# Kernel tuning notes

Hardware: AMD Instinct MI355X
Metric: run time of the kernel (lower is better)

## Reference

```python
"""Hybrid macaron decoder layer (Hymba-style parallel head groups).

Per layer:
  x = x + 1/2 * SwiGLU_1(RMSNorm(x))
  h = RMSNorm(x); [A | B] = split(h @ W_in)
      A: dilated sliding-window softmax attention with ALiBi, LongNet mixture of
         (window, dilation) = (128,1), (512,4), (2048,16), merged by softmax denominators
      B: chunked gated DeltaNet with short causal conv on q/k/v, per-head decay,
         output gated RMSNorm
  x = x + W_out @ concat(A_out, B_out)
  x = x + 1/2 * SwiGLU_2(RMSNorm(x))
final RMSNorm.

Inputs: x (BATCH, SEQ, D_MODEL) float32; per-layer weights stacked on a leading DEPTH axis.
Output: (BATCH, SEQ, D_MODEL).
"""
import jax
import jax.numpy as jnp
from jax import lax
import numpy as np

D_MODEL = 1024
BATCH = 4
SEQ = 4096
DEPTH = 1

ATTN_HEADS = 8
ATTN_HEAD_DIM = 64
ATTN_WIDTH = ATTN_HEADS * ATTN_HEAD_DIM
DILATED_PATTERNS = ((128, 1), (512, 4), (2048, 16))
ATTN_BLOCK = 128
DN_HEADS = 4
DN_HEAD_DIM = 128
DN_WIDTH = DN_HEADS * DN_HEAD_DIM
DN_CHUNK = 64
CONV_WIDTH = 4
MIX_WIDTH = ATTN_WIDTH + DN_WIDTH
IN_SECTIONS = (ATTN_WIDTH, ATTN_WIDTH, ATTN_WIDTH, DN_WIDTH, DN_WIDTH, DN_WIDTH, DN_HEADS, DN_HEADS, DN_WIDTH)
IN_COLS = sum(IN_SECTIONS)
D_FF = 2816
NORM_EPS = 1e-6
L2_EPS = 1e-6
INIT_NOISE = 0.02


def rms_norm(x, gain):
    xf = x.astype(jnp.float32)
    y = xf * lax.rsqrt(jnp.mean(xf * xf, axis=-1, keepdims=True) + NORM_EPS)
    return (y * gain.astype(jnp.float32)).astype(x.dtype)


def swiglu(h, w_gate, w_up, w_down):
    return (jax.nn.silu(h @ w_gate) * (h @ w_up)) @ w_down


def alibi_slopes(n_heads):
    return jnp.asarray(np.array([2.0 ** (-8.0 * (i + 1) / n_heads) for i in range(n_heads)], dtype=np.float32))


def dilated_window_attention(q, k, v, slopes, window, dilation):
    """Causal dilated sliding window: query t attends to t - j*dilation, j = 0..window/dilation.

    q, k, v: (B, S, H, Dh) float32. Keys are gathered by stride: the sequence is split into
    `dilation` residue classes, inside each a plain banded window of window/dilation steps.
    Returns normalised output (B,S,H,Dh), row max (B,S,H), softmax denominator (B,S,H).
    """
    B, S, H, Dh = q.shape
    L = S // dilation
    W = window // dilation
    nb = -(-L // ATTN_BLOCK)
    Lp = nb * ATTN_BLOCK

    def residues(t):
        return t.reshape(B, L, dilation, H, Dh).transpose(0, 2, 3, 1, 4).reshape(B * dilation, H, L, Dh)

    qr = jnp.pad(residues(q), ((0, 0), (0, 0), (0, Lp - L), (0, 0))).reshape(B * dilation, H, nb, ATTN_BLOCK, Dh)

    def band(t):
        t = jnp.pad(residues(t), ((0, 0), (0, 0), (ATTN_BLOCK, Lp - L), (0, 0)))
        t = t.reshape(B * dilation, H, nb + 1, ATTN_BLOCK, Dh)
        return jnp.concatenate([t[:, :, :-1], t[:, :, 1:]], axis=3)

    kb, vb = band(k), band(v)
    s = jnp.einsum('zhnqd,zhnkd->zhnqk', qr, kb) * (Dh ** -0.5)
    qi = jnp.arange(ATTN_BLOCK)[:, None]
    kj = jnp.arange(2 * ATTN_BLOCK)[None, :]
    steps = qi + ATTN_BLOCK - kj
    key_idx = jnp.arange(nb)[:, None, None] * ATTN_BLOCK + kj - ATTN_BLOCK
    valid = (steps >= 0) & (steps <= W) & (key_idx >= 0)
    bias = -slopes[:, None, None, None] * (steps * dilation).astype(jnp.float32)
    s = jnp.where(valid, s + bias, -jnp.inf)
    m = jnp.max(s, axis=-1)
    p = jnp.exp(s - m[..., None])
    l = jnp.sum(p, axis=-1)
    o = jnp.einsum('zhnqk,zhnkd->zhnqd', p, vb) / l[..., None]

    def back(t):
        extra = t.shape[4:]
        t = t.reshape(B, dilation, H, Lp, *extra)[:, :, :, :L]
        perm = (0, 3, 1, 2) + tuple(range(4, 4 + len(extra)))
        return t.transpose(perm).reshape(B, S, H, *extra)

    return back(o), back(m), back(l)


def dilated_attention(q, k, v):
    """LongNet mixture of dilations: outputs weighted by their softmax denominators."""
    slopes = alibi_slopes(q.shape[2])
    outs, maxes, denoms = [], [], []
    for window, dilation in DILATED_PATTERNS:
        o, m, l = dilated_window_attention(q, k, v, slopes, window, dilation)
        outs.append(o)
        maxes.append(m)
        denoms.append(l)
    m_all = jnp.stack(maxes)
    wts = jnp.stack(denoms) * jnp.exp(m_all - jnp.max(m_all, axis=0, keepdims=True))
    return jnp.einsum('pbsh,pbshd->bshd', wts, jnp.stack(outs)) / jnp.sum(wts, axis=0)[..., None]


def gated_delta_rule(q, k, v, beta, g):
    """Chunked gated delta rule, S_t = a_t S_{t-1}(I - b_t k_t k_t^T) + b_t v_t k_t^T, o_t = S_t q_t.

    q, k: (B,S,H,Dk) unit-norm; v: (B,S,H,Dv); beta, g: (B,S,H), g = log a_t <= 0. All float32.
    """
    B, S, H, Dk = q.shape
    Dv = v.shape[-1]
    C = DN_CHUNK
    N = S // C

    def chunks(t):
        return jnp.moveaxis(t.reshape(B, N, C, H, *t.shape[3:]), 3, 1)

    q = chunks(q) * (Dk ** -0.5)
    k, v, beta = chunks(k), chunks(v), chunks(beta)
    g = jnp.cumsum(chunks(g), axis=-1)
    causal = jnp.tril(jnp.ones((C, C), dtype=bool))
    strict = jnp.tril(jnp.ones((C, C), dtype=bool), k=-1)
    decay = jnp.exp(jnp.where(causal, g[..., :, None] - g[..., None, :], -jnp.inf))
    k_beta = k * beta[..., None]
    a_mat = jnp.where(strict, jnp.einsum('bhnck,bhnjk->bhncj', k_beta, k) * decay, 0.0)
    eye = jnp.eye(C, dtype=q.dtype)
    rhs = jnp.concatenate([v * beta[..., None], k_beta * jnp.exp(g)[..., None]], axis=-1)
    sol = lax.linalg.triangular_solve(eye + a_mat, rhs, left_side=True, lower=True)
    u, w = sol[..., :Dv], sol[..., Dv:]
    attn_intra = jnp.where(causal, jnp.einsum('bhnck,bhnjk->bhncj', q, k) * decay, 0.0)

    def step(state, xs):
        q_n, k_n, u_n, w_n, g_n, a_n = xs
        v_new = u_n - jnp.einsum('bhck,bhkv->bhcv', w_n, state)
        o_n = (jnp.einsum('bhck,bhkv->bhcv', q_n * jnp.exp(g_n)[..., None], state)
               + jnp.einsum('bhcj,bhjv->bhcv', a_n, v_new))
        g_last = g_n[..., -1]
        k_dec = k_n * jnp.exp(g_last[..., None] - g_n)[..., None]
        state = state * jnp.exp(g_last)[..., None, None] + jnp.einsum('bhck,bhcv->bhkv', k_dec, v_new)
        return state, o_n

    xs = tuple(jnp.moveaxis(t, 2, 0) for t in (q, k, u, w, g, attn_intra))
    state0 = jnp.zeros((B, H, Dk, Dv), q.dtype)
    _, o = lax.scan(step, state0, xs)
    return o.transpose(1, 0, 3, 2, 4).reshape(B, S, H, Dv)


def hybrid_mixer(h, w_in, conv_w, a_log, dt_bias, dn_norm, w_out):
    """h: (B,S,D) normalised input -> (B,S,D) mixed output."""
    B, S, _ = h.shape
    f32 = jnp.float32
    split_points = np.cumsum(IN_SECTIONS)[:-1].tolist()
    aq, ak, av, dq, dk, dv, beta_raw, decay_raw, gate = jnp.split(h @ w_in, split_points, axis=-1)

    def attn_heads(t):
        return t.reshape(B, S, ATTN_HEADS, ATTN_HEAD_DIM).astype(f32)

    attn = dilated_attention(attn_heads(aq), attn_heads(ak), attn_heads(av))
    attn = attn.reshape(B, S, ATTN_WIDTH).astype(h.dtype)

    qkv = jnp.concatenate([dq, dk, dv], axis=-1)
    qkv_pad = jnp.pad(qkv, ((0, 0), (CONV_WIDTH - 1, 0), (0, 0)))
    conv = qkv_pad[:, 0:S] * conv_w[0]
    for j in range(1, CONV_WIDTH):
        conv = conv + qkv_pad[:, j:j + S] * conv_w[j]
    dq, dk, dv = jnp.split(jax.nn.silu(conv).astype(f32), 3, axis=-1)

    def dn_heads(t):
        return t.reshape(B, S, DN_HEADS, DN_HEAD_DIM)

    def l2n(t):
        return t * lax.rsqrt(jnp.sum(t * t, axis=-1, keepdims=True) + L2_EPS)

    beta = jax.nn.sigmoid(beta_raw.astype(f32))
    g = -jnp.exp(a_log.astype(f32)) * jax.nn.softplus(decay_raw.astype(f32) + dt_bias.astype(f32))
    o = gated_delta_rule(l2n(dn_heads(dq)), l2n(dn_heads(dk)), dn_heads(dv), beta, g)
    o = (o * lax.rsqrt(jnp.mean(o * o, axis=-1, keepdims=True) + NORM_EPS) * dn_norm.astype(f32)
         * jax.nn.silu(dn_heads(gate.astype(f32))))
    dn = o.reshape(B, S, DN_WIDTH).astype(h.dtype)

    return jnp.concatenate([attn, dn], axis=-1) @ w_out


def setup_inputs(seed: int = 0) -> dict:
    key = jax.random.key(seed)
    ks = jax.random.split(key, 17)
    f32 = jnp.float32
    L = DEPTH

    def normal(k, shape, scale):
        return jax.random.normal(k, shape, f32) * scale

    def gain(k, shape):
        return 1.0 + INIT_NOISE * jax.random.normal(k, shape, f32)

    dt = jnp.exp(jax.random.uniform(ks[9], (L, DN_HEADS), f32, float(np.log(1e-3)), float(np.log(1e-1))))
    return {
        "x": normal(ks[0], (BATCH, SEQ, D_MODEL), 1.0),
        "norm_ffn1": gain(ks[1], (L, D_MODEL)),
        "ffn1_gate": normal(ks[2], (L, D_MODEL, D_FF), D_MODEL ** -0.5),
        "ffn1_up": normal(ks[3], (L, D_MODEL, D_FF), D_MODEL ** -0.5),
        "ffn1_down": normal(ks[4], (L, D_FF, D_MODEL), D_FF ** -0.5),
        "norm_mix": gain(ks[5], (L, D_MODEL)),
        "w_in": normal(ks[6], (L, D_MODEL, IN_COLS), D_MODEL ** -0.5),
        "conv_w": normal(ks[7], (L, CONV_WIDTH, 3 * DN_WIDTH), CONV_WIDTH ** -0.5),
        "a_log": jnp.log(jax.random.uniform(ks[8], (L, DN_HEADS), f32, 1.0, 16.0)),
        "dt_bias": dt + jnp.log(-jnp.expm1(-dt)),
        "dn_norm": gain(ks[10], (L, DN_HEAD_DIM)),
        "w_out": normal(ks[11], (L, MIX_WIDTH, D_MODEL), MIX_WIDTH ** -0.5),
        "norm_ffn2": gain(ks[12], (L, D_MODEL)),
        "ffn2_gate": normal(ks[13], (L, D_MODEL, D_FF), D_MODEL ** -0.5),
        "ffn2_up": normal(ks[14], (L, D_MODEL, D_FF), D_MODEL ** -0.5),
        "ffn2_down": normal(ks[15], (L, D_FF, D_MODEL), D_FF ** -0.5),
        "norm_final": gain(ks[16], (D_MODEL,)),
    }


def reference(x, norm_ffn1, ffn1_gate, ffn1_up, ffn1_down, norm_mix, w_in, conv_w, a_log, dt_bias,
              dn_norm, w_out, norm_ffn2, ffn2_gate, ffn2_up, ffn2_down, norm_final):
    for i in range(DEPTH):
        x = x + 0.5 * swiglu(rms_norm(x, norm_ffn1[i]), ffn1_gate[i], ffn1_up[i], ffn1_down[i])
        x = x + hybrid_mixer(rms_norm(x, norm_mix[i]), w_in[i], conv_w[i], a_log[i], dt_bias[i],
                             dn_norm[i], w_out[i])
        x = x + 0.5 * swiglu(rms_norm(x, norm_ffn2[i]), ffn2_gate[i], ffn2_up[i], ffn2_down[i])
    return rms_norm(x, norm_final)
```

## Files before the change

### kernel.hip

```cpp
#include <hip/hip_runtime.h>
#include <hip/hip_cooperative_groups.h>
#include <cstdio>
#include <cstdint>
namespace cg = cooperative_groups;
namespace pg8 {
#define PG8_LAS __attribute__((address_space(3)))
typedef unsigned short bf16_t;
typedef short bf16x8 __attribute__((ext_vector_type(8)));
typedef float f32x4 __attribute__((ext_vector_type(4)));
typedef unsigned u32x4 __attribute__((ext_vector_type(4)));
constexpr int BM = 256, BK = 64, HALF = 128, HTB = HALF * BK * 2  , STAGE_BYTES = 8 * HTB, NXCD = 8, WGM = 8;

__host__ __device__ __forceinline__ int lds_byte(int r, int c) { const int st = (r >> 4) * 2 + (c >> 5), rr = r & 15, cc = c & 31, ob = rr * 64 + cc * 2; return st * 1024 + (ob ^ (((ob >> 9) & 1) << 5)); }
__host__ __device__ __forceinline__ void stage_rc(int b, int& R, int& C) { const int st = b / 1024, sb = b % 1024, swz = sb ^ (((sb >> 9) & 1) << 5); R = (st >> 1) * 16 + swz / 64; C = (st & 1) * 32 + (swz % 64) / 2; }
__host__ __device__ __forceinline__ int perm32(int rho) { const int n = rho >> 4, i = rho & 15; return 8 * (i >> 2) + 4 * n + (i & 3); }

struct Unit { int pm, pn; };
struct Gemm { const bf16_t* A; const bf16_t* Bt; int M, N, K; };

struct StaticOrder {
    int nM, nN, nwg, G, c;
    __host__ __device__ void init(int M, int N, int G_, int c_) { nM = M / BM; nN = N / BM; nwg = nM * nN; G = G_; c = c_; }
    __host__ __device__ bool next(int i, Unit& u) const {
        const long L = (long)i * G + c; if (L >= nwg) return false;
// ... 46 lines not shown
                            unsigned lo = cvt_pk_bf16(v[0], v[1]), hi = cvt_pk_bf16(v[2], v[3]); unsigned long long pk = ((unsigned long long)hi << 32) | lo;
                            *(unsigned long long*)(xb + off + bj * HALF + n * 16) = pk; } }
                if (XB) { ss += __shfl_xor(ss, 16); ss += __shfl_xor(ss, 32); if (fq == 0) SS[(size_t)row * 16 + u.pn * 4 + wc] = ss; }
                asm volatile("" ::: "memory"); }
    }
};
struct EpiProj {
    static constexpr bool PERM = true, AFTER_DRAIN = false;
    bf16_t* Qh; bf16_t* KVh; bf16_t* P2; float* BD; const float* SS;
    __device__ __forceinline__ void operator()(const f32x4 (&acc)[2][2][4][2], const Unit& u, int wr, int wc, int fr, int fq) const {
        const int row0 = u.pm * BM + wr * 64 + fr;
        if (u.pn == 14) {
            if (wc == 0 && fq == 0) {
#pragma unroll
                for (int ai = 0; ai < 2; ++ai)
#pragma unroll
                    for (int m = 0; m < 4; ++m) { const int row = row0 + ai * HALF + m * 16; const float rs = row_rs(SS, row);
                        *(f32x4*)(BD + (size_t)row * 8) = acc[ai][0][m][0] * rs; *(f32x4*)(BD + (size_t)row * 8 + 4) = acc[ai][0][m][1] * rs; }
            }
            return;
        }
#pragma unroll
        for (int ai = 0; ai < 2; ++ai)
#pragma unroll
            for (int m = 0; m < 4; ++m) { const int row = row0 + ai * HALF + m * 16, bb = row >> 12, t = row & 4095; const float rs = row_rs(SS, row);
#pragma unroll
                for (int bj = 0; bj < 2; ++bj) { const int col = u.pn * BM + bj * HALF + wc * 32 + 8 * fq;
                    bf16_t* dst;
                    if (u.pn < 6) { const int sec = col >> 9, hc = col & 511, hh = hc >> 6, d = hc & 63; const size_t rt = (size_t)(bb * 8 + hh) * 4096 + t;
                        dst = (sec == 0) ? Qh + rt * 64 + d : KVh + rt * 128 + (sec - 1) * 64 + d; }
                    else dst = P2 + (size_t)row * 2048 + (col - 1536);
                    const f32x4 v0 = acc[ai][bj][m][0] * rs, v1 = acc[ai][bj][m][1] * rs; u32x4 w;
                    w.x = cvt_pk_bf16(v0[0], v0[1]); w.y = cvt_pk_bf16(v0[2], v0[3]); w.z = cvt_pk_bf16(v1[0], v1[1]); w.w = cvt_pk_bf16(v1[2], v1[3]);
                    *(u32x4*)dst = w; } }
    }
};
struct EpiStoreBf16 {
    static constexpr bool PERM = true, AFTER_DRAIN = false;
    bf16_t* O; int ldc;
    __device__ __forceinline__ void operator()(const f32x4 (&acc)[2][2][4][2], const Unit& u, int wr, int wc, int fr, int fq) const {
        const int row0 = u.pm * BM + wr * 64 + fr; const int col0 = u.pn * BM + wc * 32 + 8 * fq;
#pragma unroll
        for (int ai = 0; ai < 2; ++ai)
#pragma unroll
            for (int m = 0; m < 4; ++m) { bf16_t* rowp = O + (size_t)(row0 + ai * HALF + m * 16) * ldc + col0;
#pragma unroll
                for (int bj = 0; bj < 2; ++bj) { const f32x4 v0 = acc[ai][bj][m][0], v1 = acc[ai][bj][m][1]; u32x4 w;
                    w.x = cvt_pk_bf16(v0[0], v0[1]); w.y = cvt_pk_bf16(v0[2], v0[3]); w.z = cvt_pk_bf16(v1[0], v1[1]); w.w = cvt_pk_bf16(v1[2], v1[3]);
                    *(u32x4*)(rowp + bj * HALF) = w; } }
    }
};
template <class Epi, class Sched, bool ALIGN_EPI = false, bool SP2 = false>
__device__ __forceinline__ void gemm_phase(PG8_LAS unsigned char* lds, const Gemm g, const Sched& S, const Epi& E) {
    const int tid = threadIdx.x, wid = __builtin_amdgcn_readfirstlane(tid >> 6), lane = tid & 63, wr = wid >> 2, wc = wid & 3, fr = lane & 15, fq = lane >> 4;
    const int K = g.K, nt = K / BK;
    unsigned voffA[2], voffB[2];
#pragma unroll
    for (int i = 0; i < 2; ++i) { int R, C; stage_rc(tid * 16 + i * 8192, R, C); const int Rb = Epi::PERM ? ((R & ~31) + perm32(R & 31)) : R;
        voffA[i] = (unsigned)(R * K + C) * 2u; voffB[i] = (unsigned)(Rb * K + C) * 2u; }
    const size_t kstep = (size_t)(BK * 2);
    const size_t hstep = (size_t)HALF * K * 2;
    const size_t tstep = 2 * hstep;
    const unsigned ldsw = (unsigned)wid * 1024u;
    const int aoff = lds_byte(wr * 64 + fr, fq * 8), boff = lds_byte(wc * 32 + fr, fq * 8);
#define PG8_SA(b, h) (((b) * 2 + (h)) * HTB)
#define PG8_SB(b, h) ((4 + (b) * 2 + (h)) * HTB)
#define PG8_STAGE(bufoff, gbase, voff) do { _Pragma("unroll") for (int _i = 0; _i < 2; ++_i) \
        __builtin_amdgcn_global_load_lds((const unsigned*)((const char*)(gbase) + (voff)[_i]), (PG8_LAS unsigned*)(lds + (bufoff) + ldsw + _i * 8192), 16, 0, 0); } while (0)
#define PG8_LDA(dst, b, h) do { _Pragma("unroll") for (int m = 0; m < 4; ++m) _Pragma("unroll") for (int k = 0; k < 2; ++k) dst[m][k] = *(const PG8_LAS bf16x8*)(lds + PG8_SA(b, h) + aoff + m * 2048 + k * 1024); } while (0)
#define PG8_LDB(dst, b, h) do { _Pragma("unroll") for (int n = 0; n < 2; ++n) _Pragma("unroll") for (int k = 0; k < 2; ++k) dst[n][k] = *(const PG8_LAS bf16x8*)(lds + PG8_SB(b, h) + boff + n * 2048 + k * 1024); } while (0)
#define PG8_MMA(ai, bj, At, Bt) do { __builtin_amdgcn_s_setprio(1); _Pragma("unroll") for (int m = 0; m < 4; ++m) _Pragma("unroll") for (int n = 0; n < 2; ++n) _Pragma("unroll") for (int k = 0; k < 2; ++k) \
        acc[ai][bj][m][n] = __builtin_amdgcn_mfma_f32_16x16x32_bf16(Bt[n][k], At[m][k], acc[ai][bj][m][n], 0, 0, 0); __builtin_amdgcn_s_setprio(0); } while (0)
#define PG8_WAIT_V(n) asm volatile("s_waitcnt vmcnt(" #n ")" ::: "memory")
#define PG8_WAIT_L(n) asm volatile("s_waitcnt lgkmcnt(" #n ")" ::: "memory")
#define PG8_BAR __builtin_amdgcn_s_barrier()
#define PG8_SCHED __builtin_amdgcn_sched_barrier(0)
    Unit cur, nxt; int ui = 0;
    if (!S.next(0, cur)) return;
    f32x4 acc[2][2][4][2];
#pragma unroll
    for (int a = 0; a < 2; ++a)
#pragma unroll
        for (int b = 0; b < 2; ++b)
#pragma unroll
            for (int m = 0; m < 4; ++m)
#pragma unroll
                for (int n = 0; n < 2; ++n) acc[a][b][m][n] = (f32x4){0.f, 0.f, 0.f, 0.f};
    bf16x8 At[4][2], B0[2][2], B1[2][2];
    const char* cA = (const char*)g.A + (size_t)cur.pm * tstep; const char* cB = (const char*)g.Bt + (size_t)cur.pn * tstep;
    S.a_ready(cur);
    if constexpr (SP2) {
        PG8_STAGE(PG8_SB(0, 0), cB, voffB); PG8_STAGE(PG8_SB(0, 1), cB + hstep, voffB); PG8_STAGE(PG8_SA(0, 0), cA, voffA); PG8_STAGE(PG8_SA(0, 1), cA + hstep, voffA);
        if (wr == 1) PG8_BAR;
        PG8_WAIT_V(2); PG8_BAR;
        PG8_STAGE(PG8_SB(1, 0), cB + kstep, voffB); PG8_STAGE(PG8_SA(1, 0), cA + kstep, voffA); PG8_STAGE(PG8_SB(1, 1), cB + hstep + kstep, voffB);
        PG8_WAIT_V(6); PG8_BAR;
    } else {
        PG8_STAGE(PG8_SB(0, 0), cB, voffB); PG8_STAGE(PG8_SA(0, 0), cA, voffA); PG8_STAGE(PG8_SB(0, 1), cB + hstep, voffB); PG8_STAGE(PG8_SA(0, 1), cA + hstep, voffA);
        if (wr == 1) PG8_BAR;
        PG8_WAIT_V(4); PG8_BAR;
        PG8_STAGE(PG8_SB(1, 0), cB + kstep, voffB); PG8_STAGE(PG8_SA(1, 0), cA + kstep, voffA); PG8_STAGE(PG8_SB(1, 1), cB + hstep + kstep, voffB);
        PG8_WAIT_V(6); PG8_BAR;
    }
    for (;;) {
        const bool has_next = S.next(ui + 1, nxt);
        const char* nA = has_next ? (const char*)g.A + (size_t)nxt.pm * tstep : cA; const char* nB = has_next ? (const char*)g.Bt + (size_t)nxt.pn * tstep : cB;
        for (int t = 0; t < nt; t += 2) {
// ... 106 lines not shown
struct Args { const float* in[17]; float* out; unsigned char* ws; };

__device__ __forceinline__ void transpose_item(const float* src, int srcN, int srccol0, bf16* dst, int dstK, int dstrow0, int k0, LAS float* scr, int lane, const float* gain = nullptr, int nvalid = 32) {
    const int c4 = (lane & 7) * 4, r0 = lane >> 3;
    f32x4 v[8];
#pragma unroll
    for (int i = 0; i < 8; ++i) v[i] = (c4 < nvalid) ? *(const f32x4*)(src + (size_t)(k0 + r0 + 8 * i) * srcN + srccol0 + c4) : (f32x4){0.f, 0.f, 0.f, 0.f};
    if (gain) {
#pragma unroll
        for (int i = 0; i < 8; ++i) v[i] = v[i] * gain[k0 + r0 + 8 * i]; }
#pragma unroll
    for (int i = 0; i < 8; ++i) { LAS float* p = scr + (r0 + 8 * i) * 33 + c4; p[0] = v[i][0]; p[1] = v[i][1]; p[2] = v[i][2]; p[3] = v[i][3]; }
    LDS_WAIT(); asm volatile("" ::: "memory");
    const int c = lane & 7;
#pragma unroll
    for (int j = 0; j < 4; ++j) { const int n = (lane >> 3) + 8 * j; const LAS float* s = scr + (8 * c) * 33 + n;
        v4u o; o.x = pk2(s[0 * 33], s[1 * 33]); o.y = pk2(s[2 * 33], s[3 * 33]); o.z = pk2(s[4 * 33], s[5 * 33]); o.w = pk2(s[6 * 33], s[7 * 33]);
        *(v4u*)(dst + (size_t)(dstrow0 + n) * dstK + k0 + 8 * c) = o; }
    LDS_WAIT(); asm volatile("" ::: "memory");
}
__device__ __forceinline__ void tr_gu(const float* gate, const float* up, bf16* dst, int r, LAS float* scr, int lane, const float* gain = nullptr) {
    const int nblk = NGU / 32, kb = r / nblk, nb = r % nblk, dstrow0 = nb * 32, pn = dstrow0 >> 8, within = dstrow0 & 255;
    transpose_item(within < 128 ? gate : up, FF, pn * 128 + (within & 127), dst, D, dstrow0, kb * 64, scr, lane, gain);
}
__device__ __forceinline__ void tr_plain(const float* src, int K, int N, bf16* dst, int r, LAS float* scr, int lane) {
    const int nblk = N / 32, kb = r / nblk, nb = r % nblk;
    transpose_item(src, N, nb * 32, dst, K, nb * 32, kb * 64, scr, lane);
}
__device__ __forceinline__ void tr_win(const float* src, bf16* dst, int r, LAS float* scr, int lane, const float* gain) {
    const int nblk = NIN / 32, kb = r / nblk, nb = r % nblk, dstrow0 = nb * 32;
    const int srccol0 = dstrow0 < 3072 ? dstrow0 : (dstrow0 < 3584 ? dstrow0 + 8 : 3072), nvalid = dstrow0 < 3584 ? 32 : (dstrow0 == 3584 ? 8 : 0);
    transpose_item(src, WIN_COLS, srccol0, dst, D, dstrow0, kb * 64, scr, lane, gain, nvalid);
}

__device__ __forceinline__ void rms_row(const float* xrow, const float* gain, int lane, f32x4 (&v)[4]) {
    const f32x4* xr = (const f32x4*)xrow + lane; const f32x4* gr = (const f32x4*)gain + lane;
    float s = 0.f;
#pragma unroll
    for (int j = 0; j < 4; ++j) { v[j] = xr[64 * j]; s += (v[j].x * v[j].x + v[j].y * v[j].y) + (v[j].z * v[j].z + v[j].w * v[j].w); }
    const float rs = 1.0f / sqrtf(wave_sum(s) * (1.f / D) + 1e-6f);
#pragma unroll
    for (int j = 0; j < 4; ++j) { const f32x4 g = gr[64 * j]; v[j] = v[j] * rs * g; }
}
__device__ __forceinline__ void store_row_bf16(bf16* orow, int lane, const f32x4 (&v)[4]) {
    v2u* o8 = (v2u*)orow + lane;
#pragma unroll
    for (int j = 0; j < 4; ++j) { v2u w; w.x = pk2(v[j].x, v[j].y); w.y = pk2(v[j].z, v[j].w); o8[64 * j] = w; }
}

__device__ __forceinline__ int kperm(int x) { return 8 * ((x & 15) >> 2) + 4 * (x >> 4) + (x & 3); }
typedef short bf16x8 __attribute__((ext_vector_type(8)));
typedef __bf16 bf16x2_t __attribute__((ext_vector_type(2)));
__device__ __forceinline__ unsigned cvtpk(float lo, float hi) { f32x2 v = {lo, hi}; bf16x2_t b = __builtin_convertvector(v, bf16x2_t); return __builtin_bit_cast(unsigned, b); }
constexpr int PQ = 0, PK = 17408, PVB = 34816, PKB = 53248, PAS = 71680, PTS = 88320, PMS = 104960, PTB = 121600, PGC = 130816;
__device__ __forceinline__ void dn_prep_item(const Args& a, LAS unsigned char* L8, int ch, int tid, int lane, int wave) {
    unsigned char* ws = a.ws;
    const bf16* PROJ = (const bf16*)(ws + WS_ACT);
    const float* BD = (const float*)(ws + WS_BD);
    const float* conv_w = a.in[7]; const float* a_log = a.in[8]; const float* dt_bias = a.in[9];
    const int bh = ch >> 6, n = ch & 63, b = bh >> 2, h = bh & 3;
    const int tok0 = b * SEQ + n * 64;
    LAS float* As = (LAS float*)(L8 + PAS); LAS float* Ts = (LAS float*)(L8 + PTS); LAS float* Ms = (LAS float*)(L8 + PMS);
    LAS float* gcs = (LAS float*)(L8 + PGC); LAS float* bts = gcs + 64;
    const int jl = lane & 15, kq = lane >> 4;
    unsigned raw[11][3];
#pragma unroll
    for (int i = 0; i < 11; ++i) { const int s = n * 64 + wave * 8 - 3 + i;
#pragma unroll
        for (int sec = 0; sec < 3; ++sec) raw[i][sec] = (s >= 0) ? *(const unsigned*)(PROJ + (size_t)(tok0 + wave * 8 - 3 + i) * P2LD + sec * 512 + h * 128 + 2 * lane) : 0u; }
    if (wave == 0) {
        const int tok = tok0 + lane;
        const float braw = BD[(size_t)tok * 8 + h], draw = BD[(size_t)tok * 8 + 4 + h] + dt_bias[h];
        const float sp = fmaxf(draw, 0.f) + log1pf(__expf(-fabsf(draw)));
        float g = -expf(a_log[h]) * sp;
#pragma unroll
        for (int o = 1; o < 64; o <<= 1) { const float t = __shfl_up(g, o); if (lane >= o) g += t; }
        gcs[lane] = g; bts[lane] = 1.0f / (1.0f + __expf(-braw));
        if (lane == 63) ((float*)(ws + WS_EG))[ch] = expf(g);
    }
    for (int i = tid; i < 64 * 65; i += 512) Ts[i] = 0.f;
    __syncthreads();
    {
        float cw[3][4][2];
#pragma unroll
        for (int sec = 0; sec < 3; ++sec)
#pragma unroll
            for (int j = 0; j < 4; ++j) { const f32x2 w = *(const f32x2*)(conv_w + j * 1536 + sec * 512 + h * 128 + 2 * lane); cw[sec][j][0] = w.x; cw[sec][j][1] = w.y; }
        const float glast = gcs[63];
        bf16* QG = (bf16*)(ws + WS_QG) + (size_t)ch * 8192; bf16* KD = (bf16*)(ws + WS_KD) + (size_t)ch * 8192;
#pragma unroll
        for (int rr = 0; rr < 8; ++rr) {
            const int r = wave * 8 + rr;
            float val[3][2];
#pragma unroll
            for (int sec = 0; sec < 3; ++sec) { float v0 = 0.f, v1 = 0.f;
#pragma unroll
                for (int j = 0; j < 4; ++j) { v0 += bflo(raw[rr + j][sec]) * cw[sec][j][0]; v1 += bfhi(raw[rr + j][sec]) * cw[sec][j][1]; }
                val[sec][0] = v0 / (1.f + __expf(-v0)); val[sec][1] = v1 / (1.f + __expf(-v1)); }
            const float ssq = wave_sum(val[0][0] * val[0][0] + val[0][1] * val[0][1]);
            const float ssk = wave_sum(val[1][0] * val[1][0] + val[1][1] * val[1][1]);
            const float rq = (1.0f / sqrtf(ssq + 1e-6f)) * 0.08838834764831845f, rk = 1.0f / sqrtf(ssk + 1e-6f);
            const float q0 = val[0][0] * rq, q1 = val[0][1] * rq, k0 = val[1][0] * rk, k1 = val[1][1] * rk;
            const float gr = gcs[r], be = bts[r], eq = __expf(gr), ek = __expf(glast - gr), bek = be * eq;
            *(LAS unsigned*)(L8 + PQ + r * 272 + 4 * lane) = cvtpk(q0, q1);
            *(LAS unsigned*)(L8 + PK + r * 272 + 4 * lane) = cvtpk(k0, k1);
            const unsigned vb = cvtpk(val[2][0] * be, val[2][1] * be), kb = cvtpk(k0 * bek, k1 * bek);
            *(LAS bf16*)(L8 + PVB + (2 * lane) * 144 + 2 * r) = (bf16)(vb & 0xffffu); *(LAS bf16*)(L8 + PVB + (2 * lane + 1) * 144 + 2 * r) = (bf16)(vb >> 16);
            *(LAS bf16*)(L8 + PKB + (2 * lane) * 144 + 2 * r) = (bf16)(kb & 0xffffu); *(LAS bf16*)(L8 + PKB + (2 * lane + 1) * 144 + 2 * r) = (bf16)(kb >> 16);
            const int d = 2 * lane;
            *(unsigned*)(QG + r * 128 + (d & 96) + kperm(d & 31)) = cvtpk(q0 * eq, q1 * eq);
            const int tp = (r & 32) + kperm(r & 31); const unsigned kd = cvtpk(k0 * ek, k1 * ek);
            KD[d * 64 + tp] = (bf16)(kd & 0xffffu); KD[(d + 1) * 64 + tp] = (bf16)(kd >> 16);
        }
    }
    __syncthreads();
    {
        bf16* Aout = (bf16*)(ws + WS_A) + (size_t)ch * 4096;
#pragma unroll
        for (int t2 = 0; t2 < 2; ++t2) {
            const int idx = 2 * wave + t2, ct = idx >> 2, jt = idx & 3;
            f32x4 acc1 = {0.f, 0.f, 0.f, 0.f}, acc2 = {0.f, 0.f, 0.f, 0.f};
#pragma unroll
            for (int ks = 0; ks < 4; ++ks) {
                const bf16x8 kc = *(const LAS bf16x8*)(L8 + PK + (16 * ct + jl) * 272 + (32 * ks + 8 * kq) * 2);
                const bf16x8 kj = *(const LAS bf16x8*)(L8 + PK + (16 * jt + jl) * 272 + (32 * ks + 8 * kq) * 2);
                const bf16x8 qc = *(const LAS bf16x8*)(L8 + PQ + (16 * ct + jl) * 272 + (32 * ks + 8 * kq) * 2);
                acc1 = __builtin_amdgcn_mfma_f32_16x16x32_bf16(kc, kj, acc1, 0, 0, 0);
                acc2 = __builtin_amdgcn_mfma_f32_16x16x32_bf16(kj, qc, acc2, 0, 0, 0);
            }
            { const int j = 16 * jt + jl; const float gj = gcs[j];
#pragma unroll
              for (int e = 0; e < 4; ++e) { const int c = 16 * ct + 4 * kq + e; As[c * 65 + j] = (j < c) ? bts[c] * acc1[e] * __expf(gcs[c] - gj) : 0.f; } }
            { const int c = 16 * ct + jl; const float gc_ = gcs[c]; float pv[4];
#pragma unroll
              for (int e = 0; e < 4; ++e) { const int j = 16 * jt + 4 * kq + e; pv[e] = (j <= c) ? acc2[e] * __expf(gc_ - gcs[j]) : 0.f; }
              v2u w; w.x = cvtpk(pv[0], pv[1]); w.y = cvtpk(pv[2], pv[3]);
              *(v2u*)(Aout + c * 64 + 32 * (jt >> 1) + 8 * kq + 4 * (jt & 1)) = w; }
        }
    }
    __syncthreads();
    if (wave == 0) {
        const int bb = lane >> 4, col = lane & 15;
        float xv[16];
#pragma unroll
        for (int c = 0; c < 16; ++c) { float s = (c == col) ? 1.f : 0.f;
#pragma unroll
            for (int j = 0; j < c; ++j) s -= As[(16 * bb + c) * 65 + 16 * bb + j] * xv[j];
            xv[c] = s; }
#pragma unroll
        for (int c = 0; c < 16; ++c) Ts[(16 * bb + c) * 65 + 16 * bb + col] = xv[c];
    }
    __syncthreads();
    {
        const int pr = tid >> 8, i = (tid >> 4) & 15, jj = tid & 15, hb = 32 * pr + 16, lb = 32 * pr;
        float s = 0.f;
#pragma unroll
        for (int k = 0; k < 16; ++k) s += As[(hb + i) * 65 + lb + k] * Ts[(lb + k) * 65 + lb + jj];
        Ms[(hb + i) * 65 + lb + jj] = s;
        __syncthreads();
        float t = 0.f;
#pragma unroll
        for (int k = 0; k < 16; ++k) t += Ts[(hb + i) * 65 + hb + k] * Ms[(hb + k) * 65 + lb + jj];
        Ts[(hb + i) * 65 + lb + jj] = -t;
    }
    __syncthreads();
    {
        const int i = tid >> 4, j0 = (tid & 15) * 2;
        float s0 = 0.f, s1 = 0.f;
#pragma unroll 8
        for (int k = 0; k < 32; ++k) { const float av = As[(32 + i) * 65 + k]; s0 += av * Ts[k * 65 + j0]; s1 += av * Ts[k * 65 + j0 + 1]; }
        Ms[(32 + i) * 65 + j0] = s0; Ms[(32 + i) * 65 + j0 + 1] = s1;
        __syncthreads();
        float t0 = 0.f, t1 = 0.f;
#pragma unroll 8
        for (int k = 0; k < 32; ++k) { const float tv = Ts[(32 + i) * 65 + 32 + k]; t0 += tv * Ms[(32 + k) * 65 + j0]; t1 += tv * Ms[(32 + k) * 65 + j0 + 1]; }
        __syncthreads();
        Ts[(32 + i) * 65 + j0] = -t0; Ts[(32 + i) * 65 + j0 + 1] = -t1;
    }
    __syncthreads();
#pragma unroll
    for (int i = 0; i < 4; ++i) { const int idx2 = tid + 512 * i, r = idx2 >> 5, c = (idx2 & 31) * 2;
        *(LAS unsigned*)(L8 + PTB + r * 144 + 2 * c) = cvtpk(Ts[r * 65 + c], Ts[r * 65 + c + 1]); }
    __syncthreads();
    {
        bf16* U = (bf16*)(ws + WS_U) + (size_t)ch * 8192; bf16* W = (bf16*)(ws + WS_W) + (size_t)ch * 8192;
        const int mt = wave & 3, ntb = 4 * (wave >> 2);
        bf16x8 ta[2];
#pragma unroll
        for (int ks = 0; ks < 2; ++ks) ta[ks] = *(const LAS bf16x8*)(L8 + PTB + (16 * mt + jl) * 144 + (32 * ks + 8 * kq) * 2);
#pragma unroll
        for (int q = 0; q < 4; ++q) { const int nt = ntb + q; f32x4 acc = {0.f, 0.f, 0.f, 0.f};
#pragma unroll
            for (int ks = 0; ks < 2; ++ks) { const bf16x8 vb = *(const LAS bf16x8*)(L8 + PVB + (16 * nt + jl) * 144 + (32 * ks + 8 * kq) * 2);
                acc = __builtin_amdgcn_mfma_f32_16x16x32_bf16(ta[ks], vb, acc, 0, 0, 0); }
            v2u w; w.x = cvtpk(acc[0], acc[1]); w.y = cvtpk(acc[2], acc[3]);
            *(v2u*)(U + (16 * nt + jl) * 64 + 16 * mt + 4 * kq) = w; }
        bf16x8 ka[2];
#pragma unroll
        for (int ks = 0; ks < 2; ++ks) ka[ks] = *(const LAS bf16x8*)(L8 + PKB + (16 * wave + jl) * 144 + (32 * ks + 8 * kq) * 2);
#pragma unroll
        for (int ctile = 0; ctile < 4; ++ctile) { f32x4 acc = {0.f, 0.f, 0.f, 0.f};
#pragma unroll
            for (int ks = 0; ks < 2; ++ks) { const bf16x8 tb = *(const LAS bf16x8*)(L8 + PTB + (16 * ctile + jl) * 144 + (32 * ks + 8 * kq) * 2);
                acc = __builtin_amdgcn_mfma_f32_16x16x32_bf16(ka[ks], tb, acc, 0, 0, 0); }
            v2u w; w.x = cvtpk(-acc[0], -acc[1]); w.y = cvtpk(-acc[2], -acc[3]);
            *(v2u*)(W + (16 * ctile + jl) * 128 + 32 * (wave >> 1) + 8 * kq + 4 * (wave & 1)) = w; }
    }
    __syncthreads();
}

__device__ __forceinline__ bf16x8 pack8(const f32x4& a, const f32x4& b) { v4u w; w.x = cvtpk(a[0], a[1]); w.y = cvtpk(a[2], a[3]); w.z = cvtpk(b[0], b[1]); w.w = cvtpk(b[2], b[3]); return __builtin_bit_cast(bf16x8, w); }
constexpr int SC_W = 0, SC_QG = 17408, SC_KDT = 34816, SC_A = 53248, SC_U = 62464, SC_BUF = 67072;
constexpr int SC_OUT = 2 * SC_BUF;
struct ScanRegs { v4u st[15]; };
__device__ __forceinline__ void sc_load(ScanRegs& R, const unsigned char* ws, int chx, int t, int qtr) {
    const unsigned vo = (unsigned)t * 16u;
    const unsigned char* pw = ws + WS_W + (size_t)chx * 16384; const unsigned char* pq = ws + WS_QG + (size_t)chx * 16384; const unsigned char* pk = ws + WS_KD + (size_t)chx * 16384;
    const unsigned char* pa = ws + WS_A + (size_t)chx * 8192; const unsigned char* pu = ws + WS_U + (size_t)chx * 16384 + qtr * 4096;
#define SC_LDG(k, p) do { R.st[k] = *(const v4u*)(p); __builtin_amdgcn_sched_barrier(0); } while (0)
    __builtin_amdgcn_sched_barrier(0);
    SC_LDG(0, pw + vo); SC_LDG(1, pw + 4096 + vo); SC_LDG(2, pw + 8192 + vo); SC_LDG(3, pw + 12288 + vo);
    SC_LDG(4, pq + vo); SC_LDG(5, pq + 4096 + vo); SC_LDG(6, pq + 8192 + vo); SC_LDG(7, pq + 12288 + vo);
    SC_LDG(8, pk + vo); SC_LDG(9, pk + 4096 + vo); SC_LDG(10, pk + 8192 + vo); SC_LDG(11, pk + 12288 + vo);
    SC_LDG(12, pa + vo); SC_LDG(13, pa + 4096 + vo); SC_LDG(14, pu + vo);
#undef SC_LDG
}
__device__ __forceinline__ void sc_write(const ScanRegs& R, LAS unsigned char* B_, int t) {
    LAS unsigned char* w16 = B_ + (t >> 4) * 272 + (t & 15) * 16;
    LAS unsigned char* k8 = B_ + (t >> 3) * 144 + (t & 7) * 16;
#define SC_STL(k, p) do { *(LAS v4u*)(p) = R.st[k]; __builtin_amdgcn_sched_barrier(0); } while (0)
    __builtin_amdgcn_sched_barrier(0);
    SC_STL(0, w16 + SC_W); SC_STL(1, w16 + SC_W + 16 * 272); SC_STL(2, w16 + SC_W + 32 * 272); SC_STL(3, w16 + SC_W + 48 * 272);
    SC_STL(4, w16 + SC_QG); SC_STL(5, w16 + SC_QG + 16 * 272); SC_STL(6, w16 + SC_QG + 32 * 272); SC_STL(7, w16 + SC_QG + 48 * 272);
    SC_STL(8, k8 + SC_KDT); SC_STL(9, k8 + SC_KDT + 32 * 144); SC_STL(10, k8 + SC_KDT + 64 * 144); SC_STL(11, k8 + SC_KDT + 96 * 144);
    SC_STL(12, k8 + SC_A); SC_STL(13, k8 + SC_A + 32 * 144); SC_STL(14, k8 + SC_U);
// ... 436 lines not shown
```

Baseline: 1.003 ms.

## Restructure DeltaNet chunk prep: wave-local gate scan, padded LDS rows, vectorized triangular solves

```diff
diff --git a/kernel.hip b/kernel.hip
--- a/kernel.hip
+++ b/kernel.hip
@@ -122,7 +122,8 @@
 };
 template <class Epi, class Sched, bool ALIGN_EPI = false, bool SP2 = false>
 __device__ __forceinline__ void gemm_phase(PG8_LAS unsigned char* lds, const Gemm g, const Sched& S, const Epi& E) {
-    const int tid = threadIdx.x, wid = __builtin_amdgcn_readfirstlane(tid >> 6), lane = tid & 63, wr = wid >> 2, wc = wid & 3, fr = lane & 15, fq = lane >> 4;
+    int tid_o = threadIdx.x; asm volatile("" : "+v"(tid_o));
+    const int tid = tid_o, wid = __builtin_amdgcn_readfirstlane(tid >> 6), lane = tid & 63, wr = wid >> 2, wc = wid & 3, fr = lane & 15, fq = lane >> 4;
     const int K = g.K, nt = K / BK;
     unsigned voffA[2], voffB[2];
 #pragma unroll
@@ -335,8 +336,10 @@
 typedef short bf16x8 __attribute__((ext_vector_type(8)));
 typedef __bf16 bf16x2_t __attribute__((ext_vector_type(2)));
 __device__ __forceinline__ unsigned cvtpk(float lo, float hi) { f32x2 v = {lo, hi}; bf16x2_t b = __builtin_convertvector(v, bf16x2_t); return __builtin_bit_cast(unsigned, b); }
-constexpr int PQ = 0, PK = 17408, PVB = 34816, PKB = 53248, PAS = 71680, PTS = 88320, PMS = 104960, PTB = 121600, PGC = 130816;
+constexpr int PP = 68;
+constexpr int PQ = 0, PK = 17408, PVB = 34816, PKB = 53248, PAS = 71680, PTS = 89088, PMS = 106496, PTB = 123904, PGC = 133120;
 __device__ __forceinline__ void dn_prep_item(const Args& a, LAS unsigned char* L8, int ch, int tid, int lane, int wave) {
+    asm volatile("" : "+v"(tid), "+v"(lane));
     unsigned char* ws = a.ws;
     const bf16* PROJ = (const bf16*)(ws + WS_ACT);
     const float* BD = (const float*)(ws + WS_BD);
@@ -351,26 +354,27 @@
     for (int i = 0; i < 11; ++i) { const int s = n * 64 + wave * 8 - 3 + i;
 #pragma unroll
         for (int sec = 0; sec < 3; ++sec) raw[i][sec] = (s >= 0) ? *(const unsigned*)(PROJ + (size_t)(tok0 + wave * 8 - 3 + i) * P2LD + sec * 512 + h * 128 + 2 * lane) : 0u; }
-    if (wave == 0) {
+    float cw[3][4][2];
+#pragma unroll
+    for (int sec = 0; sec < 3; ++sec)
+#pragma unroll
+        for (int j = 0; j < 4; ++j) { const f32x2 w = *(const f32x2*)(conv_w + j * 1536 + sec * 512 + h * 128 + 2 * lane); cw[sec][j][0] = w.x; cw[sec][j][1] = w.y; }
+    float gpre, beta_l;
+    {
         const int tok = tok0 + lane;
         const float braw = BD[(size_t)tok * 8 + h], draw = BD[(size_t)tok * 8 + 4 + h] + dt_bias[h];
         const float sp = fmaxf(draw, 0.f) + log1pf(__expf(-fabsf(draw)));
         float g = -expf(a_log[h]) * sp;
 #pragma unroll
         for (int o = 1; o < 64; o <<= 1) { const float t = __shfl_up(g, o); if (lane >= o) g += t; }
-        gcs[lane] = g; bts[lane] = 1.0f / (1.0f + __expf(-braw));
-        if (lane == 63) ((float*)(ws + WS_EG))[ch] = expf(g);
-    }
-    for (int i = tid; i < 64 * 65; i += 512) Ts[i] = 0.f;
-    __syncthreads();
-    {
-        float cw[3][4][2];
-#pragma unroll
-        for (int sec = 0; sec < 3; ++sec)
-#pragma unroll
-            for (int j = 0; j < 4; ++j) { const f32x2 w = *(const f32x2*)(conv_w + j * 1536 + sec * 512 + h * 128 + 2 * lane); cw[sec][j][0] = w.x; cw[sec][j][1] = w.y; }
-        const float glast = gcs[63];
+        gpre = g; beta_l = 1.0f / (1.0f + __expf(-braw));
+        if (wave == 0) { gcs[lane] = g; bts[lane] = beta_l; if (lane == 63) ((float*)(ws + WS_EG))[ch] = expf(g); }
+    }
+    for (int i = tid; i < 64 * PP; i += 512) Ts[i] = 0.f;
+    {
+        const float glast = __builtin_bit_cast(float, __builtin_amdgcn_readlane(__builtin_bit_cast(int, gpre), 63));
         bf16* QG = (bf16*)(ws + WS_QG) + (size_t)ch * 8192; bf16* KD = (bf16*)(ws + WS_KD) + (size_t)ch * 8192;
+        unsigned vbp[8], kbp[8], kdp[8];
 #pragma unroll
         for (int rr = 0; rr < 8; ++rr) {
             const int r = wave * 8 + rr;
@@ -384,17 +388,25 @@
             const float ssk = wave_sum(val[1][0] * val[1][0] + val[1][1] * val[1][1]);
             const float rq = (1.0f / sqrtf(ssq + 1e-6f)) * 0.08838834764831845f, rk = 1.0f / sqrtf(ssk + 1e-6f);
             const float q0 = val[0][0] * rq, q1 = val[0][1] * rq, k0 = val[1][0] * rk, k1 = val[1][1] * rk;
-            const float gr = gcs[r], be = bts[r], eq = __expf(gr), ek = __expf(glast - gr), bek = be * eq;
+            const float gr = __builtin_bit_cast(float, __builtin_amdgcn_readlane(__builtin_bit_cast(int, gpre), r)), be = __builtin_bit_cast(float, __builtin_amdgcn_readlane(__builtin_bit_cast(int, beta_l), r));
+            const float eq = __expf(gr), ek = __expf(glast - gr), bek = be * eq;
             *(LAS unsigned*)(L8 + PQ + r * 272 + 4 * lane) = cvtpk(q0, q1);
             *(LAS unsigned*)(L8 + PK + r * 272 + 4 * lane) = cvtpk(k0, k1);
-            const unsigned vb = cvtpk(val[2][0] * be, val[2][1] * be), kb = cvtpk(k0 * bek, k1 * bek);
-            *(LAS bf16*)(L8 + PVB + (2 * lane) * 144 + 2 * r) = (bf16)(vb & 0xffffu); *(LAS bf16*)(L8 + PVB + (2 * lane + 1) * 144 + 2 * r) = (bf16)(vb >> 16);
-            *(LAS bf16*)(L8 + PKB + (2 * lane) * 144 + 2 * r) = (bf16)(kb & 0xffffu); *(LAS bf16*)(L8 + PKB + (2 * lane + 1) * 144 + 2 * r) = (bf16)(kb >> 16);
+            vbp[rr] = cvtpk(val[2][0] * be, val[2][1] * be); kbp[rr] = cvtpk(k0 * bek, k1 * bek); kdp[rr] = cvtpk(k0 * ek, k1 * ek);
             const int d = 2 * lane;
             *(unsigned*)(QG + r * 128 + (d & 96) + kperm(d & 31)) = cvtpk(q0 * eq, q1 * eq);
-            const int tp = (r & 32) + kperm(r & 31); const unsigned kd = cvtpk(k0 * ek, k1 * ek);
-            KD[d * 64 + tp] = (bf16)(kd & 0xffffu); KD[(d + 1) * 64 + tp] = (bf16)(kd >> 16);
-        }
+        }
+#define PREP_LO4(p) (v4u){((p)[0] & 0xffffu) | ((p)[1] << 16), ((p)[2] & 0xffffu) | ((p)[3] << 16), ((p)[4] & 0xffffu) | ((p)[5] << 16), ((p)[6] & 0xffffu) | ((p)[7] << 16)}
+#define PREP_HI4(p) (v4u){((p)[0] >> 16) | ((p)[1] & 0xffff0000u), ((p)[2] >> 16) | ((p)[3] & 0xffff0000u), ((p)[4] >> 16) | ((p)[5] & 0xffff0000u), ((p)[6] >> 16) | ((p)[7] & 0xffff0000u)}
+        *(LAS v4u*)(L8 + PVB + (2 * lane) * 144 + 16 * wave) = PREP_LO4(vbp); *(LAS v4u*)(L8 + PVB + (2 * lane + 1) * 144 + 16 * wave) = PREP_HI4(vbp);
+        *(LAS v4u*)(L8 + PKB + (2 * lane) * 144 + 16 * wave) = PREP_LO4(kbp); *(LAS v4u*)(L8 + PKB + (2 * lane + 1) * 144 + 16 * wave) = PREP_HI4(kbp);
+        const int r0 = wave * 8, tpA = (r0 & 32) + kperm(r0 & 31), tpB = (r0 & 32) + kperm((r0 + 4) & 31);
+        const v4u klo = PREP_LO4(kdp), khi = PREP_HI4(kdp);
+        bf16* kd0 = KD + (2 * lane) * 64; bf16* kd1 = KD + (2 * lane + 1) * 64;
+        *(v2u*)(kd0 + tpA) = (v2u){klo.x, klo.y}; *(v2u*)(kd0 + tpB) = (v2u){klo.z, klo.w};
+        *(v2u*)(kd1 + tpA) = (v2u){khi.x, khi.y}; *(v2u*)(kd1 + tpB) = (v2u){khi.z, khi.w};
+#undef PREP_LO4
+#undef PREP_HI4
     }
     __syncthreads();
     {
@@ -413,7 +425,7 @@
             }
             { const int j = 16 * jt + jl; const float gj = gcs[j];
 #pragma unroll
-              for (int e = 0; e < 4; ++e) { const int c = 16 * ct + 4 * kq + e; As[c * 65 + j] = (j < c) ? bts[c] * acc1[e] * __expf(gcs[c] - gj) : 0.f; } }
+              for (int e = 0; e < 4; ++e) { const int c = 16 * ct + 4 * kq + e; As[c * PP + j] = (j < c) ? bts[c] * acc1[e] * __expf(gcs[c] - gj) : 0.f; } }
             { const int c = 16 * ct + jl; const float gc_ = gcs[c]; float pv[4];
 #pragma unroll
               for (int e = 0; e < 4; ++e) { const int j = 16 * jt + 4 * kq + e; pv[e] = (j <= c) ? acc2[e] * __expf(gc_ - gcs[j]) : 0.f; }
@@ -424,46 +436,91 @@
     __syncthreads();
     if (wave == 0) {
         const int bb = lane >> 4, col = lane & 15;
+        const LAS float* Ab = As + (16 * bb) * PP + 16 * bb;
         float xv[16];
-#pragma unroll
-        for (int c = 0; c < 16; ++c) { float s = (c == col) ? 1.f : 0.f;
-#pragma unroll
-            for (int j = 0; j < c; ++j) s -= As[(16 * bb + c) * 65 + 16 * bb + j] * xv[j];
-            xv[c] = s; }
-#pragma unroll
-        for (int c = 0; c < 16; ++c) Ts[(16 * bb + c) * 65 + 16 * bb + col] = xv[c];
+        xv[0] = (col == 0) ? 1.f : 0.f;
+        {
+            f32x4 ar[9][2];
+#pragma unroll
+            for (int c = 1; c <= 8; ++c)
+#pragma unroll
+                for (int q = 0; q < 2; ++q) if (4 * q < c) ar[c][q] = *(const LAS f32x4*)(Ab + c * PP + 4 * q);
+            __builtin_amdgcn_sched_barrier(0);
+#pragma unroll
+            for (int c = 1; c <= 8; ++c) { float s = (c == col) ? 1.f : 0.f;
+#pragma unroll
+                for (int j = 0; j < c; ++j) s -= ar[c][j >> 2][j & 3] * xv[j];
+                xv[c] = s; }
+        }
+        __builtin_amdgcn_sched_barrier(0);
+        {
+            f32x4 ar[7][4];
+#pragma unroll
+            for (int c = 9; c < 16; ++c)
+#pragma unroll
+                for (int q = 0; q < 4; ++q) if (4 * q < c) ar[c - 9][q] = *(const LAS f32x4*)(Ab + c * PP + 4 * q);
+            __builtin_amdgcn_sched_barrier(0);
+#pragma unroll
+            for (int c = 9; c < 16; ++c) { float s = (c == col) ? 1.f : 0.f;
+#pragma unroll
+                for (int j = 0; j < c; ++j) s -= ar[c - 9][j >> 2][j & 3] * xv[j];
+                xv[c] = s; }
+        }
+#pragma unroll
+        for (int c = 0; c < 16; ++c) Ts[(16 * bb + c) * PP + 16 * bb + col] = xv[c];
     }
     __syncthreads();
     {
         const int pr = tid >> 8, i = (tid >> 4) & 15, jj = tid & 15, hb = 32 * pr + 16, lb = 32 * pr;
+        f32x4 a4[4]; float tc[16];
+#pragma unroll
+        for (int q = 0; q < 4; ++q) a4[q] = *(const LAS f32x4*)(As + (hb + i) * PP + lb + 4 * q);
+#pragma unroll
+        for (int k = 0; k < 16; ++k) tc[k] = Ts[(lb + k) * PP + lb + jj];
+        __builtin_amdgcn_sched_barrier(0);
         float s = 0.f;
 #pragma unroll
-        for (int k = 0; k < 16; ++k) s += As[(hb + i) * 65 + lb + k] * Ts[(lb + k) * 65 + lb + jj];
-        Ms[(hb + i) * 65 + lb + jj] = s;
+        for (int k = 0; k < 16; ++k) s += a4[k >> 2][k & 3] * tc[k];
+        Ms[(hb + i) * PP + lb + jj] = s;
+#pragma unroll
+        for (int q = 0; q < 4; ++q) a4[q] = *(const LAS f32x4*)(Ts + (hb + i) * PP + hb + 4 * q);
         __syncthreads();
+#pragma unroll
+        for (int k = 0; k < 16; ++k) tc[k] = Ms[(hb + k) * PP + lb + jj];
+        __builtin_amdgcn_sched_barrier(0);
         float t = 0.f;
 #pragma unroll
-        for (int k = 0; k < 16; ++k) t += Ts[(hb + i) * 65 + hb + k] * Ms[(hb + k) * 65 + lb + jj];
-        Ts[(hb + i) * 65 + lb + jj] = -t;
+        for (int k = 0; k < 16; ++k) t += a4[k >> 2][k & 3] * tc[k];
+        Ts[(hb + i) * PP + lb + jj] = -t;
     }
     __syncthreads();
     {
         const int i = tid >> 4, j0 = (tid & 15) * 2;
+        f32x4 a8[8]; f32x2 tc[32];
+#pragma unroll
+        for (int q = 0; q < 8; ++q) a8[q] = *(const LAS f32x4*)(As + (32 + i) * PP + 4 * q);
+#pragma unroll
+        for (int k = 0; k < 32; ++k) tc[k] = *(const LAS f32x2*)(Ts + k * PP + j0);
+        __builtin_amdgcn_sched_barrier(0);
         float s0 = 0.f, s1 = 0.f;
-#pragma unroll 8
-        for (int k = 0; k < 32; ++k) { const float av = As[(32 + i) * 65 + k]; s0 += av * Ts[k * 65 + j0]; s1 += av * Ts[k * 65 + j0 + 1]; }
-        Ms[(32 + i) * 65 + j0] = s0; Ms[(32 + i) * 65 + j0 + 1] = s1;
+#pragma unroll
+        for (int k = 0; k < 32; ++k) { const float av = a8[k >> 2][k & 3]; s0 += av * tc[k].x; s1 += av * tc[k].y; }
+        *(LAS f32x2*)(Ms + (32 + i) * PP + j0) = (f32x2){s0, s1};
+#pragma unroll
+        for (int q = 0; q < 8; ++q) a8[q] = *(const LAS f32x4*)(Ts + (32 + i) * PP + 32 + 4 * q);
         __syncthreads();
+#pragma unroll
+        for (int k = 0; k < 32; ++k) tc[k] = *(const LAS f32x2*)(Ms + (32 + k) * PP + j0);
+        __builtin_amdgcn_sched_barrier(0);
         float t0 = 0.f, t1 = 0.f;
-#pragma unroll 8
-        for (int k = 0; k < 32; ++k) { const float tv = Ts[(32 + i) * 65 + 32 + k]; t0 += tv * Ms[(32 + k) * 65 + j0]; t1 += tv * Ms[(32 + k) * 65 + j0 + 1]; }
-        __syncthreads();
-        Ts[(32 + i) * 65 + j0] = -t0; Ts[(32 + i) * 65 + j0 + 1] = -t1;
-    }
-    __syncthreads();
-#pragma unroll
-    for (int i = 0; i < 4; ++i) { const int idx2 = tid + 512 * i, r = idx2 >> 5, c = (idx2 & 31) * 2;
-        *(LAS unsigned*)(L8 + PTB + r * 144 + 2 * c) = cvtpk(Ts[r * 65 + c], Ts[r * 65 + c + 1]); }
+#pragma unroll
+        for (int k = 0; k < 32; ++k) { const float tv = a8[k >> 2][k & 3]; t0 += tv * tc[k].x; t1 += tv * tc[k].y; }
+        *(LAS f32x2*)(Ts + (32 + i) * PP + j0) = (f32x2){-t0, -t1};
+    }
+    __syncthreads();
+#pragma unroll
+    for (int i = 0; i < 4; ++i) { const int idx2 = tid + 512 * i, r = idx2 >> 5, c = (idx2 & 31) * 2; const f32x2 tv = *(const LAS f32x2*)(Ts + r * PP + c);
+        *(LAS unsigned*)(L8 + PTB + r * 144 + 2 * c) = cvtpk(tv.x, tv.y); }
     __syncthreads();
     {
         bf16* U = (bf16*)(ws + WS_U) + (size_t)ch * 8192; bf16* W = (bf16*)(ws + WS_W) + (size_t)ch * 8192;
```

After: 994.0 us. No clear change (-0.9%).
